# Performance work log

Hardware: AMD Instinct MI355X
Metric: run time of the kernel (lower is better)

## Reference

```python
import jax, jax.numpy as jnp
from jax import lax

D_MODEL = 1024
BATCH = 8
SEQ = 2048
DEPTH = 2

GRID_W = 64
CTX_LEN = 256
Q_BLOCK = 128
ROPE_THETA = 10000.0
EPS = 1e-6

GQA_HEADS = 8
GQA_KV_HEADS = 2
GQA_GROUP = GQA_HEADS // GQA_KV_HEADS
GQA_HEAD_DIM = 64
GQA_SCALE = GQA_HEAD_DIM ** -0.5
MLA_HEADS = 8
MLA_Q_RANK = 384
MLA_KV_RANK = 256
MLA_NOPE_DIM = 64
MLA_ROPE_DIM = 32
MLA_V_DIM = 64
MLA_SCALE = (MLA_NOPE_DIM + MLA_ROPE_DIM) ** -0.5
MLA_UQ_WIDTH = MLA_HEADS * (MLA_NOPE_DIM + MLA_ROPE_DIM)
MLA_UKV_WIDTH = MLA_HEADS * (MLA_NOPE_DIM + MLA_V_DIM)
FOURIER_GROUPS = 4
FOURIER_GROUP_DIM = 128
FOURIER_WIDTH = FOURIER_GROUPS * FOURIER_GROUP_DIM
N_BRANCH = 3
FFN_HIDDEN = -(-8 * D_MODEL // (3 * 256)) * 256

IN_WIDTHS = (
    GQA_HEADS * GQA_HEAD_DIM,
    GQA_KV_HEADS * GQA_HEAD_DIM,
    GQA_KV_HEADS * GQA_HEAD_DIM,
    MLA_Q_RANK,
    MLA_KV_RANK,
    MLA_ROPE_DIM,
    FOURIER_WIDTH,
    N_BRANCH * D_MODEL,
)
IN_WIDTH = sum(IN_WIDTHS)


def rms_norm(x, g):
    xf = x.astype(jnp.float32)
    y = xf * lax.rsqrt(jnp.mean(xf * xf, axis=-1, keepdims=True) + EPS)
    return (y * g.astype(jnp.float32)).astype(x.dtype)


def modulate(x, g, shift, scale):
    return rms_norm(x, g) * (1 + scale) + shift


def split_in(p):
    idx, acc = [], 0
    for w in IN_WIDTHS[:-1]:
        acc += w
        idx.append(acc)
    return jnp.split(p, idx, axis=-1)


def axial_rope_tables(rows, dim):
    row_id = jnp.repeat(jnp.arange(rows), GRID_W)
    col_id = jnp.tile(jnp.arange(GRID_W), rows)
    half = dim // 2
    freqs = ROPE_THETA ** (-jnp.arange(0, half, 2, dtype=jnp.float32) / half)

    def axis_angles(pos):
        ang = pos.astype(jnp.float32)[:, None] * freqs[None, :]
        return jnp.concatenate([ang, ang], axis=-1)

    ang = jnp.concatenate([axis_angles(row_id), axis_angles(col_id)], axis=-1)
    return jnp.cos(ang), jnp.sin(ang)


def apply_rope(x, cos, sin):
    dim = x.shape[-1]
    q = dim // 4
    xr = x.reshape(*x.shape[:-1], 2, 2, q)
    rot = jnp.concatenate([-xr[..., 1:2, :], xr[..., 0:1, :]], axis=-2).reshape(x.shape)
    out = x.astype(jnp.float32) * cos[None, :, None, :] + rot.astype(jnp.float32) * sin[None, :, None, :]
    return out.astype(x.dtype)


def attend(q, k, v, scale):
    B, N = q.shape[:2]
    nb = N // Q_BLOCK
    qb = jnp.moveaxis(q.reshape(B, nb, Q_BLOCK, *q.shape[2:]), 1, 0)

    def one_block(qblk):
        s = jnp.einsum('bqkgd,bmkd->bkgqm', qblk, k, preferred_element_type=jnp.float32) * scale
        p = jax.nn.softmax(s, axis=-1).astype(v.dtype)
        return jnp.einsum('bkgqm,bmke->bqkge', p, v)

    o = lax.map(one_block, qb)
    o = jnp.moveaxis(o, 0, 1)
    return o.reshape(B, N, -1)


def gqa_queries(pq, g_q, rope):
    B, N, _ = pq.shape
    q = rms_norm(pq.reshape(B, N, GQA_HEADS, GQA_HEAD_DIM), g_q)
    if rope is not None:
        q = apply_rope(q, *rope)
    return q.reshape(B, N, GQA_KV_HEADS, GQA_GROUP, GQA_HEAD_DIM)


def gqa_keys_values(pk, pv, g_k, rope):
    B, N, _ = pk.shape
    k = rms_norm(pk.reshape(B, N, GQA_KV_HEADS, GQA_HEAD_DIM), g_k)
    if rope is not None:
        k = apply_rope(k, *rope)
    v = pv.reshape(B, N, GQA_KV_HEADS, GQA_HEAD_DIM)
    return k, v


def mla_queries(pcq, g_cq, w_uq, g_qn, g_qr, rope):
    B, N, _ = pcq.shape
    q = (rms_norm(pcq, g_cq) @ w_uq).reshape(B, N, MLA_HEADS, MLA_NOPE_DIM + MLA_ROPE_DIM)
    qn = rms_norm(q[..., :MLA_NOPE_DIM], g_qn)
    qr = rms_norm(q[..., MLA_NOPE_DIM:], g_qr)
    if rope is not None:
        qr = apply_rope(qr, *rope)
    return jnp.concatenate([qn, qr], axis=-1)[:, :, :, None, :]


def mla_keys_values(pckv, pkr, g_ckv, w_ukv, g_kn, g_kr, rope):
    B, N, _ = pckv.shape
    kv = (rms_norm(pckv, g_ckv) @ w_ukv).reshape(B, N, MLA_HEADS, MLA_NOPE_DIM + MLA_V_DIM)
    kn = rms_norm(kv[..., :MLA_NOPE_DIM], g_kn)
    v = kv[..., MLA_NOPE_DIM:]
    kr = rms_norm(pkr, g_kr)[:, :, None, :]
    if rope is not None:
        kr = apply_rope(kr, *rope)
    k = jnp.concatenate([kn, jnp.broadcast_to(kr, (B, N, MLA_HEADS, MLA_ROPE_DIM))], axis=-1)
    return k, v


def fourier_mix(pf):
    B, N, _ = pf.shape
    f = pf.astype(jnp.float32).reshape(B, N, FOURIER_GROUPS, FOURIER_GROUP_DIM)
    f = jnp.fft.fft2(f, axes=(1, 3), norm="ortho").real
    return f.reshape(B, N, FOURIER_WIDTH).astype(pf.dtype)


def merge_branches(ya, yb, yc, pg, b_gate, w_br_a, w_br_b, w_br_c, w_out):
    B, N, _ = pg.shape
    g = jax.nn.sigmoid((pg + b_gate).astype(jnp.float32)).astype(ya.dtype)
    g = g.reshape(B, N, N_BRANCH, D_MODEL)
    m = g[:, :, 0] * (ya @ w_br_a) + g[:, :, 1] * (yb @ w_br_b) + g[:, :, 2] * (yc @ w_br_c)
    return m @ w_out


def swiglu(h, w_in, w_out):
    gate, up = jnp.split(h @ w_in, 2, axis=-1)
    return (jax.nn.silu(gate) * up) @ w_out


def setup_inputs(seed: int = 0) -> dict:
    key = jax.random.key(seed)
    ks = jax.random.split(key, 32)
    L, D = DEPTH, D_MODEL
    f32 = jnp.float32

    def w(k, shape, fan_in, gain=1.0):
        return jax.random.normal(k, shape, f32) * (gain * fan_in ** -0.5)

    def gain(k, shape):
        return 1.0 + 0.1 * jax.random.normal(k, shape, f32)

    def bias(k, shape):
        return 0.01 * jax.random.normal(k, shape, f32)

    return {
        "x": jax.random.normal(ks[0], (BATCH, SEQ, D), f32),
        "c": jax.random.normal(ks[1], (BATCH, D), f32),
        "ctx": jax.random.normal(ks[2], (BATCH, CTX_LEN, D), f32),
        "c_ctx": jax.random.normal(ks[3], (D,), f32),
        "w_mod": w(ks[4], (L, D, 6 * D), D, 0.5),
        "b_mod": bias(ks[5], (L, 6 * D)),
        "g_norm1": gain(ks[6], (L, D)),
        "g_norm2": gain(ks[7], (L, D)),
        "w_in": w(ks[8], (L, D, IN_WIDTH), D),
        "g_q_gqa": gain(ks[9], (L, GQA_HEAD_DIM)),
        "g_k_gqa": gain(ks[10], (L, GQA_HEAD_DIM)),
        "g_cq": gain(ks[11], (L, MLA_Q_RANK)),
        "g_ckv": gain(ks[12], (L, MLA_KV_RANK)),
        "w_uq": w(ks[13], (L, MLA_Q_RANK, MLA_UQ_WIDTH), MLA_Q_RANK),
        "w_ukv": w(ks[14], (L, MLA_KV_RANK, MLA_UKV_WIDTH), MLA_KV_RANK),
        "g_q_nope": gain(ks[15], (L, MLA_NOPE_DIM)),
        "g_k_nope": gain(ks[16], (L, MLA_NOPE_DIM)),
        "g_q_rope": gain(ks[17], (L, MLA_ROPE_DIM)),
        "g_k_rope": gain(ks[18], (L, MLA_ROPE_DIM)),
        "b_gate": bias(ks[19], (L, N_BRANCH * D)),
        "w_br_a": w(ks[20], (L, GQA_HEADS * GQA_HEAD_DIM, D), GQA_HEADS * GQA_HEAD_DIM),
        "w_br_b": w(ks[21], (L, MLA_HEADS * MLA_V_DIM, D), MLA_HEADS * MLA_V_DIM),
        "w_br_c": w(ks[22], (L, FOURIER_WIDTH, D), FOURIER_WIDTH),
        "w_out": w(ks[23], (L, D, D), D),
        "w_ffn_in": w(ks[24], (L, D, 2 * FFN_HIDDEN), D),
        "w_ffn_out": w(ks[25], (L, FFN_HIDDEN, D), FFN_HIDDEN),
    }


def reference(x, c, ctx, c_ctx, w_mod, b_mod, g_norm1, g_norm2, w_in, g_q_gqa, g_k_gqa,
              g_cq, g_ckv, w_uq, w_ukv, g_q_nope, g_k_nope, g_q_rope, g_k_rope, b_gate,
              w_br_a, w_br_b, w_br_c, w_out, w_ffn_in, w_ffn_out):
    B, N, D = x.shape
    ROWS = N // GRID_W
    rope_a = axial_rope_tables(ROWS, GQA_HEAD_DIM)
    rope_b = axial_rope_tables(ROWS, MLA_ROPE_DIM)
    silu_c = jax.nn.silu(c)
    silu_cc = jax.nn.silu(c_ctx)
    xc = ctx

    for l in range(DEPTH):
        last = l == DEPTH - 1
        mod = (silu_c @ w_mod[l] + b_mod[l])[:, None, :]
        mod_c = (silu_cc @ w_mod[l] + b_mod[l])[None, None, :]
        sh1, sc1, gt1, sh2, sc2, gt2 = jnp.split(mod, 6, axis=-1)
        csh1, csc1, cgt1, csh2, csc2, cgt2 = jnp.split(mod_c, 6, axis=-1)

        h = modulate(x, g_norm1[l], sh1, sc1)
        hc = modulate(xc, g_norm1[l], csh1, csc1)
        p_q, p_k, p_v, p_cq, p_ckv, p_kr, p_f, p_g = split_in(h @ w_in[l])
        c_q, c_k, c_v, c_cq, c_ckv, c_kr, c_f, c_g = split_in(hc @ w_in[l])

        kc_a, vc_a = gqa_keys_values(c_k, c_v, g_k_gqa[l], None)
        kc_b, vc_b = mla_keys_values(c_ckv, c_kr, g_ckv[l], w_ukv[l], g_k_nope[l], g_k_rope[l], None)

        q_a = gqa_queries(p_q, g_q_gqa[l], rope_a)
        k_a, v_a = gqa_keys_values(p_k, p_v, g_k_gqa[l], rope_a)
        ya = attend(q_a, jnp.concatenate([kc_a, k_a], axis=1),
                    jnp.concatenate([vc_a, v_a], axis=1), GQA_SCALE)
        q_b = mla_queries(p_cq, g_cq[l], w_uq[l], g_q_nope[l], g_q_rope[l], rope_b)
        k_b, v_b = mla_keys_values(p_ckv, p_kr, g_ckv[l], w_ukv[l], g_k_nope[l], g_k_rope[l], rope_b)
        yb = attend(q_b, jnp.concatenate([kc_b, k_b], axis=1),
                    jnp.concatenate([vc_b, v_b], axis=1), MLA_SCALE)
        yc = fourier_mix(p_f)

        x_new = x + gt1 * merge_branches(ya, yb, yc, p_g, b_gate[l], w_br_a[l], w_br_b[l],
                                         w_br_c[l], w_out[l])
        x_new = x_new + gt2 * swiglu(modulate(x_new, g_norm2[l], sh2, sc2), w_ffn_in[l], w_ffn_out[l])

        if not last:
            qc_a = gqa_queries(c_q, g_q_gqa[l], None)
            yca = attend(qc_a, kc_a, vc_a, GQA_SCALE)
            qc_b = mla_queries(c_cq, g_cq[l], w_uq[l], g_q_nope[l], g_q_rope[l], None)
            ycb = attend(qc_b, kc_b, vc_b, MLA_SCALE)
            ycc = fourier_mix(c_f)
            xc = xc + cgt1 * merge_branches(yca, ycb, ycc, c_g, b_gate[l], w_br_a[l], w_br_b[l],
                                            w_br_c[l], w_out[l])
            xc = xc + cgt2 * swiglu(modulate(xc, g_norm2[l], csh2, csc2), w_ffn_in[l], w_ffn_out[l])

        x = x_new

    return x
```

## Files before the change

kernel.hip:

```cpp
#include <hip/hip_runtime.h>
#include <hip/hip_cooperative_groups.h>
#include <cstdint>
#include <cstdio>
namespace cg = cooperative_groups;

#ifndef MK_MULTI
#define MK_MULTI 0
#endif

#define LAS __attribute__((address_space(3)))
typedef unsigned short bf16;
typedef short bf16x8 __attribute__((ext_vector_type(8)));
typedef short s16x4 __attribute__((ext_vector_type(4)));
typedef float f32x2 __attribute__((ext_vector_type(2)));
typedef float f32x4 __attribute__((ext_vector_type(4)));
typedef float f32x16 __attribute__((ext_vector_type(16)));
typedef unsigned u32x2 __attribute__((ext_vector_type(2)));
typedef unsigned u32x4 __attribute__((ext_vector_type(4)));
typedef __bf16 bf16x2_t __attribute__((ext_vector_type(2)));

constexpr int DM = 1024, NB = 8, SEQ = 2048, CTX = 256, NKEY = CTX + SEQ;
constexpr int ML = NB * SEQ, MC = NB * CTX, MT = ML + MC;
constexpr int INW = 5024, NINP = 5120;
constexpr int FFH = 2816;
// ... 609 lines not shown
        float sacc = 0.f;
#pragma unroll
        for (int r = 0; r < 16; ++r) { p0[r] = __builtin_amdgcn_exp2f(p0[r] - mrun); p1[r] = __builtin_amdgcn_exp2f(p1[r] - mrun); sacc += p0[r] + p1[r]; }
        l_reg += sacc;
        u32x4 w0, w1, w2, w3;
        w0 = (u32x4){cvtpk(p0[0], p0[1]), cvtpk(p0[2], p0[3]), cvtpk(p0[4], p0[5]), cvtpk(p0[6], p0[7])};
        w1 = (u32x4){cvtpk(p0[8], p0[9]), cvtpk(p0[10], p0[11]), cvtpk(p0[12], p0[13]), cvtpk(p0[14], p0[15])};
        w2 = (u32x4){cvtpk(p1[0], p1[1]), cvtpk(p1[2], p1[3]), cvtpk(p1[4], p1[5]), cvtpk(p1[6], p1[7])};
        w3 = (u32x4){cvtpk(p1[8], p1[9]), cvtpk(p1[10], p1[11]), cvtpk(p1[12], p1[13]), cvtpk(p1[14], p1[15])};
        pv(o, vb0 + buf * VSLOT, __builtin_bit_cast(bf16x8, w0), __builtin_bit_cast(bf16x8, w1), __builtin_bit_cast(bf16x8, w2), __builtin_bit_cast(bf16x8, w3));
    }
#undef DMA_TILE
    { auto rr = __builtin_amdgcn_permlane32_swap(__float_as_uint(l_reg), __float_as_uint(l_reg), false, false); l_reg = __uint_as_float(rr[0]) + __uint_as_float(rr[1]); }
    if (hi == 0) wsf[32 + r32] = l_reg;
    asm volatile("s_waitcnt lgkmcnt(0)" ::: "memory");
    float rli[16];
#pragma unroll
    for (int r = 0; r < 16; ++r) rli[r] = __builtin_amdgcn_rcpf(wsf[32 + crow(r, hi)]);
    LAS bf16* stg = (LAS bf16*)(shm + L_OST) + wid * 2048;
#pragma unroll
    for (int r = 0; r < 16; ++r) { const int orow = crow(r, hi);
#pragma unroll
        for (int d0 = 0; d0 < 2; ++d0) stg[orow * 64 + d0 * 32 + r32] = (bf16)(cvtpk(o[d0][r] * rli[r], 0.f) & 0xffffu); }
    asm volatile("s_waitcnt lgkmcnt(0)" ::: "memory");
    bf16* Ow = O + (size_t)(wid * 32) * po;
#pragma unroll
    for (int i = 0; i < 4; ++i) { const int row = i * 8 + (lane >> 3), ch = lane & 7; const u32x4 v = *(const LAS u32x4*)(stg + row * 64 + ch * 8); *(u32x4*)(Ow + (size_t)row * po + ch * 8) = v; }
    asm volatile("s_waitcnt lgkmcnt(0)" ::: "memory");
    __syncthreads();
}
}


#define RLX_AGENT __ATOMIC_RELAXED, __HIP_MEMORY_SCOPE_AGENT
#define XB_TMO      128
#define XB_XCNT(j)  (256  + 64 * (j))
#define XB_XSUB(j)  (1280 + 64 * (j))
#define XB_XGEN(j)  (2304 + 64 * (j))
#define XB_TOP      3328
#define XB_TOPGEN   3392
#define XCD_BAR_WORDS 3456
#define XB_SPIN_CAP (1u << 18)
__device__ __forceinline__ unsigned xb_ld(unsigned* p)              { return __hip_atomic_load(p, __ATOMIC_RELAXED, __HIP_MEMORY_SCOPE_AGENT); }
__device__ __forceinline__ unsigned xb_add(unsigned* p, unsigned v) { return __hip_atomic_fetch_add(p, v, __ATOMIC_RELAXED, __HIP_MEMORY_SCOPE_AGENT); }
__device__ __forceinline__ unsigned xb_xcc_id() { return (unsigned)__builtin_amdgcn_s_getreg((3 << 11) | 20) & 0xFu; }
#define XB_SPIN(cond, bar) do { unsigned _sp = 0; while (cond) { __builtin_amdgcn_s_sleep(1); \
    if ((++_sp & 255u) == 0u) { if (xb_ld(&(bar)[XB_TMO])) break; if (_sp > XB_SPIN_CAP) { atomicAdd(&(bar)[XB_TMO], 1u); break; } } } } while (0)
struct XcdBarrier { unsigned* bar; unsigned x; volatile LAS unsigned* st; };
__device__ __forceinline__ XcdBarrier xcd_barrier_post(unsigned* bar, volatile LAS unsigned* st) {
    XcdBarrier b; b.bar = bar; b.x = xb_xcc_id(); b.st = st;
    if (threadIdx.x == 0) (void)xb_add(&bar[XB_XCNT(b.x)], 1u);
    return b;
}
__device__ __forceinline__ void xcd_barrier_complete(unsigned* bar, unsigned x, unsigned& nloc, unsigned& nx) {
    const unsigned G = gridDim.x * gridDim.y * gridDim.z;
    unsigned sum, cnt, mine, sp = 0u;
    for (;;) {
        sum = 0u; cnt = 0u; mine = 0u;
#pragma unroll
        for (unsigned j = 0; j < 16; ++j) { const unsigned c = xb_ld(&bar[XB_XCNT(j)]); sum += c; cnt += (c > 0u) ? 1u : 0u; mine = (j == x) ? c : mine; }
        if (sum == G) break;
        __builtin_amdgcn_s_sleep(1);
        if ((++sp & 255u) == 0u) { if (xb_ld(&bar[XB_TMO])) break; if (sp > XB_SPIN_CAP) { atomicAdd(&bar[XB_TMO], 1u); break; } }
    }
    nloc = mine > 0u ? mine : 1u; nx = cnt > 0u ? cnt : 1u;
}
// ... 157 lines not shown
    run_xjob(F, base, kin(kp, 14) + (size_t)l * 256 * 1024, 1024, kin(kp, 12) + l * 256, (bf16*)(F.ws + O_WUKV), 256, 0, M_WUKV, 256, 1024);
    run_xjob(F, base, kin(kp, 20) + (size_t)l * 512 * 1024, 1024, nullptr, (bf16*)(F.ws + O_WBR), 1536, 0, M_NAT, 512, 1024);
    run_xjob(F, base, kin(kp, 21) + (size_t)l * 512 * 1024, 1024, nullptr, (bf16*)(F.ws + O_WBR), 1536, 512, M_NAT, 512, 1024);
    run_xjob(F, base, kin(kp, 22) + (size_t)l * 512 * 1024, 1024, nullptr, (bf16*)(F.ws + O_WBR), 1536, 1024, M_NAT, 512, 1024);
    run_xjob(F, base, kin(kp, 23) + (size_t)l * 1024 * 1024, 1024, nullptr, (bf16*)(F.ws + O_WOUT), 1024, 0, M_NAT, 1024, 1024);
}
__device__ __forceinline__ void convert_weights_ffn(const Ctx& F, KP kp, int l) {
    int base = 0;
    run_xjob(F, base, kin(kp, 24) + (size_t)l * 1024 * 2 * FFH, 2 * FFH, nullptr, (bf16*)(F.ws + O_WFI), 1024, 0, M_FFI, 1024, 2 * FFH);
    run_xjob(F, base, kin(kp, 25) + (size_t)l * FFH * 1024, 1024, nullptr, (bf16*)(F.ws + O_WFO), FFH, 0, M_NAT, FFH, 1024);
}

struct F1Sched {
    int nb_tok, G, c, row0, rows_per_b, nunits; const char* A; const char* PF;
    __device__ __forceinline__ bool next(int i, Unit& u) const {
        const long L = (long)i * G + c; if (L >= nunits) return false;
        const int j = (int)L % nb_tok, bg = (int)L / nb_tok, gch = bg & 3, b = bg >> 2;
        u.pm = b * 4 + gch; u.pn = j; u.kb = 0; u.A = A; u.B = PF + ((size_t)(row0 + b * rows_per_b + j * 256) * 512 + gch * 128) * 2; return true;
    }
};
struct F2Sched {
    int nM, G, c, row0, rows_per_b, nunits; const char* DN; const char* ZT; size_t K2;
    __device__ __forceinline__ bool next(int i, Unit& u) const {
        const long L = (long)i * G + c; if (L >= nunits) return false;
        const int pn = (int)L & 1, r = (int)L >> 1, pm = r % nM, b = r / nM;
        u.pm = (row0 + b * rows_per_b) / 256 + pm; u.pn = pn; u.kb = 0;
        u.A = DN + (size_t)pm * 256 * K2 * 2; u.B = ZT + ((size_t)b * 512 + pn * 256) * K2 * 2; return true;
    }
};

#ifndef DIAG_SUB
#define DIAG_SUB -1
#endif
#define SUB_ON(k) (DIAG_SUB < 0 || DIAG_SUB == (k))
#ifndef DIAG_PART
#define DIAG_PART 0xffff
#endif
#define PART_ON(b) ((DIAG_PART & (b)) != 0)
__global__ void __launch_bounds__(NTHR, 2) fwd_kernel(Args args) {
    extern __shared__ __attribute__((aligned(16))) unsigned char lds_raw[];
    const int c = (int)blockIdx.x, G = (int)gridDim.x;
#if !MK_MULTI
    cg::grid_group grid = cg::this_grid();
    if (threadIdx.x < 2) ((volatile LAS unsigned*)((LAS unsigned char*)lds_raw + LDS_MISC))[threadIdx.x] = 0u;
    __syncthreads();
    const XcdBarrier xbar = xcd_barrier_post((unsigned*)(*(unsigned char* const __attribute__((address_space(4)))*)((KP)__builtin_amdgcn_kernarg_segment_ptr() + 216) + O_CTL) + 1024, (volatile LAS unsigned*)((LAS unsigned char*)lds_raw + LDS_MISC));
#define GRID_SYNC(first) do { if (first) grid.sync(); else xcd_barrier(xbar); } while (0)
#else
#define GRID_SYNC(first) do {} while (0)
#endif
    for (int ph = args.ph_lo; ph < args.ph_hi; ++ph) {
        KP kp = (KP)__builtin_amdgcn_kernarg_segment_ptr(); asm volatile("" : "+s"(kp));
        int tid_ = threadIdx.x; asm volatile("" : "+v"(tid_));
        Ctx F; F.lds = (LAS unsigned char*)lds_raw; F.tid = tid_; F.lane = tid_ & 63; F.wave = __builtin_amdgcn_readfirstlane(tid_ >> 6);
        F.G = G; F.vcu = (G % 8 == 0) ? (c % 8) * (G / 8) + c / 8 : c;
        unsigned char* ws = kws(kp); F.ws = ws; float* const outp = kout(kp);
        const float* mod = (const float*)(ws + O_MOD);
        const float* ropeA = (const float*)(ws + O_ROPEA); const float* ropeB = (const float*)(ws + O_ROPEB);
        float* stat_cq = (float*)(ws + O_STATCQ); float* stat_ckv = (float*)(ws + O_STATCKV);
        bf16* HB = (bf16*)(ws + O_HB); bf16* PF = (bf16*)(ws + O_PF); bf16* QA = (bf16*)(ws + O_QA); bf16* QBN = (bf16*)(ws + O_QBN); bf16* QBR = (bf16*)(ws + O_QBR);
        bf16* CQ = (bf16*)(ws + O_CQ); bf16* CKV = (bf16*)(ws + O_CKV); bf16* KA = (bf16*)(ws + O_KA); bf16* VA = (bf16*)(ws + O_VA); bf16* KB = (bf16*)(ws + O_KB); bf16* VB = (bf16*)(ws + O_VB);
        bf16* GT = (bf16*)(ws + O_G); bf16* ACT = (bf16*)(ws + O_G); bf16* MB = HB; bf16* YC = PF;
        float* XC = (float*)(ws + O_XC);
        if (ph == 0) { if (SUB_ON(10))
            { mod_items(F, kp); table_items(F); convert_weights_main(F, kp, 0); }
        } else {
            const int l = (ph - 1) / 10, sub = (ph - 1) % 10;
            const bool L1 = (l == 1);
            const int nMt = L1 ? 64 : 72;
            const float* xin_lat = L1 ? outp : kin(kp, 0); const float* xin_ctx = L1 ? XC : kin(kp, 2);
            const float* mod_l = mod + (size_t)l * 9 * 6144;
            bf16* ZT = L1 ? (bf16*)(ws + O_ZT1) : (bf16*)outp; bf16* ZTC = (bf16*)outp + (size_t)8 * 512 * 4096;
            switch (sub) {
            case 0: if (SUB_ON(0)) {
                if (L1) convert_weights_main(F, kp, 1);
                norm_pass(F, xin_lat, xin_ctx, HB, kin(kp, 6) + l * 1024, mod_l, 0, MT);
            } break;
            case 1: if (SUB_ON(1)) {
                EpiIn E{QA, KA, VA, CQ, CKV, KB, PF, GT, stat_cq, stat_ckv, kin(kp, 9) + l * 64, kin(kp, 10) + l * 64, kin(kp, 18) + l * 32, kin(kp, 19) + l * 3072, ropeA, ropeB};
                const Gemm g{1024, 1024, 1024};
                RectSched S{L1 ? 64 : 72, 8, 0, G, c, 1, ~0ull, (const char*)HB, 0, 0, (const char*)(ws + O_WIN), (size_t)256 * 1024 * 2, (size_t)256 * 1024 * 2, 0};
                pg8::gemm_phase(F.lds, g, S, E);
                if (L1) { RectSched S2{8, 3, 64, G, c, 1, 0x542ull, (const char*)HB, 0, 0, (const char*)(ws + O_WIN), (size_t)256 * 1024 * 2, (size_t)256 * 1024 * 2, 0};
                    pg8::gemm_phase(F.lds, g, S2, E); }
            } break;
            case 2: if (SUB_ON(2)) {
                if (PART_ON(1)) { EpiUq E{QBN, QBR, stat_cq, kin(kp, 15) + l * 64, kin(kp, 17) + l * 32, ropeB}; const Gemm g{384, 384, 384};
                  RectSched S{L1 ? 64 : 72, 3, 0, G, c, 1, ~0ull, (const char*)CQ, 0, 0, (const char*)(ws + O_WUQ), (size_t)256 * 384 * 2, (size_t)256 * 384 * 2, 0};
                  pg8::gemm_phase(F.lds, g, S, E); }
                if (PART_ON(2)) { EpiUkv E{KB, VB, stat_ckv, kin(kp, 16) + l * 64}; const Gemm g{256, 256, 256};
                  RectSched S{72, 4, 0, G, c, 1, ~0ull, (const char*)CKV, 0, 0, (const char*)(ws + O_WUKV), (size_t)256 * 256 * 2, (size_t)256 * 256 * 2, 0};
                  pg8::gemm_phase(F.lds, g, S, E); }
                if (PART_ON(4)) { EpiF1 E{ZT, 2048}; const Gemm g{128, 512, 128};
                  F1Sched S{8, G, c, 0, 2048, 256, (const char*)(ws + O_DFTC), (const char*)PF};
                  pg8::gemm_phase(F.lds, g, S, E); }
                if (PART_ON(8) && !L1) { EpiF1 E{ZTC, 256}; const Gemm g{128, 512, 128};
                  F1Sched S{1, G, c, ML, 256, 32, (const char*)(ws + O_DFTC), (const char*)PF};
                  pg8::gemm_phase(F.lds, g, S, E); }
            } break;
            case 3: if (SUB_ON(3)) {
                LAS unsigned char* shm = F.lds;
                for (int i = 0;; ++i) {
                    const int L = i * G + c; if (L >= 512) break; const int qb = L & 7, h = (L >> 3) & 7, b = L >> 6;
                    const size_t row0 = (size_t)b * SEQ + qb * 256; const size_t key0 = (size_t)b * NKEY;
                    att::attn_unit<64>(QA + row0 * 512 + h * 64, 512, nullptr, 0, KA + key0 * 128 + (h >> 2) * 64, 128, VA + key0 * 128 + (h >> 2) * 64, 128, QA + row0 * 512 + h * 64, 512, NKEY / 64, shm);
                }
                for (int i = 0;; ++i) {
                    const int L = i * G + c; if (L >= 512) break; const int qb = L & 7, h = (L >> 3) & 7, b = L >> 6;
                    const size_t row0 = (size_t)b * SEQ + qb * 256; const size_t key0 = (size_t)b * NKEY;
                    att::attn_unit<96>(QBN + row0 * 512 + h * 64, 512, QBR + row0 * 256 + h * 32, 256, KB + key0 * 768 + h * 96, 768, VB + key0 * 512 + h * 64, 512, QBN + row0 * 512 + h * 64, 512, NKEY / 64, shm);
                }
                if (!L1) {
                    for (int i = 0;; ++i) {
                        const int L = i * G + c; if (L >= 128) break; const int h = L & 7, b = (L >> 3) & 7; const bool mla = L >= 64;
                        const size_t row0 = (size_t)ML + b * CTX; const size_t key0 = (size_t)b * NKEY;
                        if (!mla) att::attn_unit<64>(QA + row0 * 512 + h * 64, 512, nullptr, 0, KA + key0 * 128 + (h >> 2) * 64, 128, VA + key0 * 128 + (h >> 2) * 64, 128, QA + row0 * 512 + h * 64, 512, CTX / 64, shm);
                        else att::attn_unit<96>(QBN + row0 * 512 + h * 64, 512, QBR + row0 * 256 + h * 32, 256, KB + key0 * 768 + h * 96, 768, VB + key0 * 512 + h * 64, 512, QBN + row0 * 512 + h * 64, 512, CTX / 64, shm);
                    }
                }
                { EpiStore E{YC, 512}; const Gemm g{4096, 4096, 4096};
                  F2Sched S{8, G, (c + 128) % G, 0, 2048, 128, (const char*)(ws + O_DN), (const char*)ZT, 4096};
                  pg8::gemm_phase(F.lds, g, S, E); }
                if (!L1) { EpiStore E{YC, 512}; const Gemm g{512, 512, 512};
                  F2Sched S{1, G, c, ML, 256, 16, (const char*)(ws + O_DN256), (const char*)ZTC, 512};
                  pg8::gemm_phase(F.lds, g, S, E); }
            } break;
            case 4: if (SUB_ON(4)) {
                EpiIn E{QA, KA, VA, CQ, CKV, KB, PF, GT, stat_cq, stat_ckv, kin(kp, 9) + l * 64, kin(kp, 10) + l * 64, kin(kp, 18) + l * 32, kin(kp, 19) + l * 3072, ropeA, ropeB};
                const Gemm g{1024, 1024, 1024};
                RectSched S{nMt, 12, 0, G, c, 1, ~0ull, (const char*)HB, 0, 0, (const char*)(ws + O_WIN) + (size_t)8 * 256 * 1024 * 2, (size_t)256 * 1024 * 2, (size_t)256 * 1024 * 2, 0};
                struct PnShift { RectSched s; __device__ __forceinline__ bool next(int i, Unit& u) const { if (!s.next(i, u)) return false; u.pn += 8; return true; } } S8{S};
                pg8::gemm_phase(F.lds, g, S8, E);
            } break;
            case 5: if (SUB_ON(5)) {
                EpiMerge E{GT, MB}; const Gemm g{512, 1536, 512};
                RectSched S{nMt, 4, 0, G, c, 3, ~0ull, (const char*)QA, (size_t)((const char*)QBN - (const char*)QA), (size_t)((const char*)YC - (const char*)QA), (const char*)(ws + O_WBR), (size_t)256 * 512 * 2, (size_t)256 * 1536 * 2, (size_t)512 * 2};
                pg8::gemm_phase(F.lds, g, S, E);
            } break;
            case 6: if (SUB_ON(6)) {
                EpiRes E{xin_lat, xin_ctx, outp, XC, mod_l + 2048}; const Gemm g{1024, 1024, 1024};
                RectSched S{nMt, 4, 0, G, c, 1, ~0ull, (const char*)MB, 0, 0, (const char*)(ws + O_WOUT), (size_t)256 * 1024 * 2, (size_t)256 * 1024 * 2, 0};
                pg8::gemm_phase(F.lds, g, S, E);
            } break;
            case 7: if (SUB_ON(7)) {
                convert_weights_ffn(F, kp, l);
                norm_pass(F, outp, XC, HB, kin(kp, 7) + l * 1024, mod_l, 3072, L1 ? ML : MT);
            } break;
            case 8: if (SUB_ON(8)) {
                EpiSwiglu E{ACT}; const Gemm g{1024, 1024, 1024};
                RectSched S{nMt, 22, 0, G, c, 1, ~0ull, (const char*)HB, 0, 0, (const char*)(ws + O_WFI), (size_t)256 * 1024 * 2, (size_t)256 * 1024 * 2, 0};
                pg8::gemm_phase(F.lds, g, S, E);
            } break;
            case 9: if (SUB_ON(9)) {
                EpiRes E{outp, XC, outp, XC, mod_l + 5120}; const Gemm g{FFH, FFH, FFH};
                RectSched S{nMt, 4, 0, G, c, 1, ~0ull, (const char*)ACT, 0, 0, (const char*)(ws + O_WFO), (size_t)256 * FFH * 2, (size_t)256 * FFH * 2, 0};
                pg8::gemm_phase(F.lds, g, S, E);
            } break;
            }
        }
        if (ph + 1 < args.ph_hi) { GRID_SYNC(ph == 0); }
    }
}

extern "C" void kernel_launch(void* const* d_in, const int* in_sizes, int n_in, void* d_out, int out_size, void* d_ws, size_t ws_size, hipStream_t stream) {
    static int grid = 0;
    if (grid == 0) {
        if (n_in != 26 || out_size != ML * DM || ws_size < O_END) { fprintf(stderr, "kernel_launch: unexpected shapes (n_in %d out %d ws %zu)\n", n_in, out_size, ws_size); grid = -1; return; }
        int dev = 0, cus = 0, per_cu = 0;
        hipGetDevice(&dev); hipDeviceGetAttribute(&cus, hipDeviceAttributeMultiprocessorCount, dev);
        if (hipFuncSetAttribute((const void*)fwd_kernel, hipFuncAttributeMaxDynamicSharedMemorySize, LDS_BYTES) != hipSuccess) { fprintf(stderr, "kernel_launch: hipFuncSetAttribute failed\n"); grid = -1; return; }
        hipOccupancyMaxActiveBlocksPerMultiprocessor(&per_cu, (const void*)fwd_kernel, NTHR, LDS_BYTES);
        if (per_cu < 1) { fprintf(stderr, "kernel_launch: occupancy query says %d blocks/CU\n", per_cu); per_cu = 1; }
        (void)hipGetLastError();
        grid = cus;
        if (grid > 256) grid = 256;
    }
    if (grid < 0) return;
    (void)hipMemsetAsync((char*)d_ws + O_CTL, 0, CTL_ZERO_BYTES, stream);
    Args a{};
    for (int i = 0; i < 26; ++i) a.in[i] = (const float*)d_in[i];
    a.out = (float*)d_out; a.ws = (unsigned char*)d_ws;
#if MK_MULTI
    for (int ph = 0; ph < NPHASE; ++ph) { a.ph_lo = ph; a.ph_hi = ph + 1; hipLaunchKernelGGL(fwd_kernel, dim3(grid), dim3(NTHR), LDS_BYTES, stream, a); }
#else
// ... 7 lines not shown
```

Baseline: 2.864 ms.

## Add software-pipelined GQA attention kernel with threshold-based lazy softmax rescale

Adds a dedicated 64-dim GQA attention routine that streams K and V tiles into a three-slot LDS ring via global_load_lds DMA. It interleaves the QK^T MFMAs of one tile with the PV MFMAs and exp of the previous tile, and only rescales the running max when it rises past a threshold. The GQA attention calls for latent and context queries now use this routine instead of the generic one. It also adds TIME_REP/PART diagnostic repeat loops, which are off by default. The goal is to hide memory latency and softmax work behind the matrix ops; the costs are more complex scheduling and a lazy-rescale threshold that could affect numerics.

Measured after the change: 2.833 ms. Within noise of the previous version (-1.1%).

```diff
diff --git a/kernel.hip b/kernel.hip
--- a/kernel.hip
+++ b/kernel.hip
@@ -665,6 +665,179 @@
 }
 
 
+namespace att64 {
+using att::crow;
+constexpr int NSLOT = 3, SLOTB = 8192;
+constexpr int LDS_K = 0, LDS_V = NSLOT * SLOTB, LDS_WS = 2 * NSLOT * SLOTB, LDS_OST = LDS_WS + NWAVES * 64 * 4, LDS_BYTES_ = LDS_OST + NWAVES * 4096;
+#define SBAR() __builtin_amdgcn_sched_barrier(0)
+__device__ __forceinline__ void glds16(const void* gsrc, unsigned lds_dst) { unsigned keep;
+    asm volatile("s_mov_b32 %0, m0\n\ts_mov_b32 m0, %2\n\ts_nop 0\n\tglobal_load_lds_dwordx4 %1, off\n\ts_mov_b32 m0, %0" : "=&s"(keep) : "v"(gsrc), "s"(lds_dst) : "memory"); }
+__device__ __forceinline__ float max3f(float a, float b, float c) { float r; asm("v_max3_f32 %0, %1, %2, %3" : "=v"(r) : "v"(a), "v"(b), "v"(c)); return r; }
+__device__ __forceinline__ float max2f(float a, float b) { float r; asm("v_max_f32_e32 %0, %1, %2" : "=v"(r) : "v"(a), "v"(b)); return r; }
+__device__ __forceinline__ float fadd_s(float a, float b) { float r; asm("v_add_f32_e32 %0, %1, %2" : "=v"(r) : "v"(a), "v"(b)); return r; }
+__device__ __forceinline__ float fsub_s(float a, float b) { float r; asm("v_sub_f32_e32 %0, %1, %2" : "=v"(r) : "v"(a), "v"(b)); return r; }
+#define WAIT_BAR(N) asm volatile("s_waitcnt vmcnt(" #N ") lgkmcnt(0)\n\ts_barrier" ::: "memory")
+__device__ __forceinline__ void qkt(f32x16& p0, f32x16& p1, const char* Kslot, const bf16x8* qr, const f32x16& negm, int r32, int hi) {
+    const char* kb = Kslot + hi * 1024 + r32 * 16;
+#pragma unroll
+    for (int d0 = 0; d0 < 4; ++d0) {
+        const bf16x8 b0 = *reinterpret_cast<const bf16x8*>(kb + d0 * 2048);
+        const bf16x8 b1 = *reinterpret_cast<const bf16x8*>(kb + d0 * 2048 + 512);
+        if (d0 == 0) { p0 = __builtin_amdgcn_mfma_f32_32x32x16_bf16(b0, qr[0], negm, 0, 0, 0); p1 = __builtin_amdgcn_mfma_f32_32x32x16_bf16(b1, qr[0], negm, 0, 0, 0); }
+        else { p0 = __builtin_amdgcn_mfma_f32_32x32x16_bf16(b0, qr[d0], p0, 0, 0, 0); p1 = __builtin_amdgcn_mfma_f32_32x32x16_bf16(b1, qr[d0], p1, 0, 0, 0); } }
+}
+typedef __attribute__((address_space(3))) const char* lds_cptr;
+typedef short v4i16_t __attribute__((ext_vector_type(4)));
+__device__ __forceinline__ void kload8(bf16x8* kf, lds_cptr kp) {
+    kf[0] = *(const LAS bf16x8*)(kp);        kf[1] = *(const LAS bf16x8*)(kp + 512);
+    kf[2] = *(const LAS bf16x8*)(kp + 2048); kf[3] = *(const LAS bf16x8*)(kp + 2560);
+    kf[4] = *(const LAS bf16x8*)(kp + 4096); kf[5] = *(const LAS bf16x8*)(kp + 4608);
+    kf[6] = *(const LAS bf16x8*)(kp + 6144); kf[7] = *(const LAS bf16x8*)(kp + 6656);
+}
+__device__ __forceinline__ void kload2(bf16x8* kf, lds_cptr kp, int j) { kf[2 * j] = *(const LAS bf16x8*)(kp + j * 2048); kf[2 * j + 1] = *(const LAS bf16x8*)(kp + j * 2048 + 512); }
+__device__ __forceinline__ s16x4 vtr(lds_cptr p) { return __builtin_bit_cast(s16x4, __builtin_amdgcn_ds_read_tr16_b64_v4i16((LAS v4i16_t*)p)); }
+__device__ __forceinline__ float rowmax(const f32x16& p0, const f32x16& p1) {
+    float a = max3f(p0[0], p0[1], p1[0]), b = max3f(p0[2], p0[3], p1[1]); a = max3f(a, p1[2], p1[3]);
+#pragma unroll
+    for (int r = 4; r < 16; r += 4) { a = max3f(a, p0[r], p0[r + 1]); b = max3f(b, p0[r + 2], p0[r + 3]); a = max3f(a, p1[r], p1[r + 1]); b = max3f(b, p1[r + 2], p1[r + 3]); }
+    const float m = max2f(a, b);
+    auto rr = __builtin_amdgcn_permlane32_swap(__float_as_uint(m), __float_as_uint(m), false, false);
+    return max2f(__uint_as_float(rr[0]), __uint_as_float(rr[1]));
+}
+template <int THRL>
+__device__ __forceinline__ void attn_unit(const bf16* Q, int pq, const bf16* __restrict__ Kh, const bf16* __restrict__ Vh, int pkv, bf16* O, int po, int NT, char* shm) {
+    int tid = threadIdx.x; asm volatile("" : "+v"(tid));
+    const int lane = tid & 63, r32 = lane & 31, hi = lane >> 5; const int wid = __builtin_amdgcn_readfirstlane(tid >> 6);
+    const bf16* Qw = Q + (size_t)(wid * 32) * pq;
+    const unsigned lds0 = (unsigned)(uintptr_t)shm;
+    float* wsf = (float*)(shm + LDS_WS) + wid * 64;
+    const bf16* ksrc = Kh + (size_t)lane * pkv + wid * 8;
+    const bf16* vsrc = Vh + (size_t)(16 * (wid & 3) + (lane >> 2)) * pkv + (wid >> 2) * 32 + (lane & 3) * 8;
+    const unsigned kdst = lds0 + LDS_K + wid * 1024, vdst = lds0 + LDS_V + wid * 1024;
+#define DMA_K(t, slot) glds16(ksrc + (size_t)(t) * 64 * pkv, (unsigned)__builtin_amdgcn_readfirstlane(kdst + (slot)))
+#define DMA_V(t, slot) glds16(vsrc + (size_t)(t) * 64 * pkv, (unsigned)__builtin_amdgcn_readfirstlane(vdst + (slot)))
+    const int vb0 = (int)(lds0 + LDS_V) + ((lane >> 4) & 1) * 32 + (lane & 3) * 8 + (4 * hi + ((lane & 15) >> 2)) * 64;
+    const char* Kbase = shm + LDS_K; bf16x8 kf[8];
+    const lds_cptr shm3 = (lds_cptr)shm; const lds_cptr kp0 = shm3 + LDS_K + hi * 1024 + r32 * 16; const lds_cptr vp0 = shm3 + LDS_V + ((lane >> 4) & 1) * 32 + (lane & 3) * 8 + (4 * hi + ((lane & 15) >> 2)) * 64;
+    DMA_K(0, 0); DMA_V(0, 0); DMA_K(1, SLOTB);
+    bf16x8 qr[4];
+#pragma unroll
+    for (int d0 = 0; d0 < 4; ++d0) qr[d0] = *reinterpret_cast<const bf16x8*>(&Qw[(size_t)r32 * pq + d0 * 16 + hi * 8]);
+    float mhat = 0.f, l_reg = 0.f; f32x16 o[2]; o[0] = f32x16{}; o[1] = f32x16{}; f32x16 negm = f32x16{}; asm volatile("" : "+v"(negm));
+    bool resc = false;
+#define START(P0, P1) do { const float rm = rowmax(P0, P1); resc = false; \
+    { const float dl = rm; mhat = fadd_s(mhat, dl); \
+      _Pragma("unroll") for (int r = 0; r < 16; ++r) { P0[r] = fsub_s(P0[r], dl); P1[r] = fsub_s(P1[r], dl); } \
+      _Pragma("unroll") for (int r = 0; r < 16; ++r) negm[r] = -mhat; asm volatile("" : "+v"(negm)); } \
+    _Pragma("unroll") for (int r = 0; r < 16; ++r) P0[r] = __builtin_amdgcn_exp2f(P0[r]); } while (0)
+#define RESC() do { if (resc) { asm volatile("s_waitcnt lgkmcnt(0)" ::: "memory"); \
+      _Pragma("unroll") for (int d_ = 0; d_ < 2; ++d_) _Pragma("unroll") for (int r = 0; r < 16; ++r) o[d_][r] *= wsf[crow(r, hi)]; } } while (0)
+    f32x16 pA0, pA1, pB0, pB1;
+    int sl_prev = 0, sl_cur = 0, sl_next = SLOTB;
+#define ROT() do { sl_prev = sl_cur; sl_cur = sl_next; sl_next = (sl_next == (NSLOT - 1) * SLOTB) ? 0 : sl_next + SLOTB; } while (0)
+    DMA_K(2, 2 * SLOTB);
+    WAIT_BAR(3);
+    qkt(pA0, pA1, Kbase, qr, negm, r32, hi); asm volatile("s_nop 15\n\ts_nop 7" : "+v"(pA0), "+v"(pA1));
+    START(pA0, pA1);
+    _Pragma("unroll") for (int r = 0; r < 16; ++r) pA1[r] = __builtin_amdgcn_exp2f(pA1[r]);
+    WAIT_BAR(0);
+    DMA_K(3, 0); DMA_V(1, SLOTB);
+    ROT();
+    kload8(kf, kp0 + sl_cur);
+    WAIT_BAR(2);
+    s16x4 vlo[8], vhi[8]; u32x4 pw0, pw1, pw2, pw3;
+#define PKW(P, B) cvtpk(P[B], P[B + 1])
+#define PAF(k) __builtin_bit_cast(bf16x8, pw##k)
+#define VFR(i) (bf16x8){vlo[i][0], vlo[i][1], vlo[i][2], vlo[i][3], vhi[i][0], vhi[i][1], vhi[i][2], vhi[i][3]}
+#define PIN(x) asm volatile("" : "+v"(x))
+#define MX3(a, b, c) __builtin_fmaxf(__builtin_fmaxf((a), (b)), (c))
+#define GAPA(MF, A0, A1, A2, A3, W0, W1, PW) do { MF; sacc += A0; sacc += A1; sacc += A2; sacc += A3; PIN(sacc); W0; W1; PIN(PW); SBAR(); } while (0)
+#define EX(v) __builtin_amdgcn_exp2f(v)
+#define GAPB(MF, X, B) do { MF; X[B] = EX(X[B]); X[B + 1] = EX(X[B + 1]); X[B + 2] = EX(X[B + 2]); X[B + 3] = EX(X[B + 3]); PIN(X); SBAR(); } while (0)
+#define VRD(i) do { vlo[i] = vtr(vp_ + (((i) >> 2) * 4096 + ((i) & 3) * 1024)); vhi[i] = vtr(vp_ + (((i) >> 2) * 4096 + ((i) & 3) * 1024 + 512)); } while (0)
+#define KRD(G, j) do { if (G) { kload2(kf, kp0 + sl_next, j); SBAR(); } } while (0)
+#define STEP(C0, C1, P0, P1, t, GK, GV, GL) do { SBAR(); \
+    const lds_cptr vp_ = vp0 + sl_prev; \
+    VRD(0); SBAR(); float sacc = (P0[0] + P0[1]); \
+    GAPA(C0 = __builtin_amdgcn_mfma_f32_32x32x16_bf16(kf[0], qr[0], negm, 0, 0, 0), P0[2], P0[3], P0[4], P0[5],     pw0[0] = PKW(P0, 0), pw0[1] = PKW(P0, 2), pw0); \
+    VRD(4); SBAR(); GAPA(C1 = __builtin_amdgcn_mfma_f32_32x32x16_bf16(kf[1], qr[0], negm, 0, 0, 0), P0[6], P0[7], P0[8], P0[9],     pw0[2] = PKW(P0, 4), pw0[3] = PKW(P0, 6), pw0); \
+    VRD(1); SBAR(); GAPA(C0 = __builtin_amdgcn_mfma_f32_32x32x16_bf16(kf[2], qr[1], C0, 0, 0, 0),   P0[10], P0[11], P0[12], P0[13], pw1[0] = PKW(P0, 8), pw1[1] = PKW(P0, 10), pw1); \
+    VRD(5); SBAR(); GAPA(C1 = __builtin_amdgcn_mfma_f32_32x32x16_bf16(kf[3], qr[1], C1, 0, 0, 0),   P0[14], P0[15], P1[0], P1[1],   pw1[2] = PKW(P0, 12), pw1[3] = PKW(P0, 14), pw1); \
+    VRD(2); SBAR(); GAPA(C0 = __builtin_amdgcn_mfma_f32_32x32x16_bf16(kf[4], qr[2], C0, 0, 0, 0),   P1[2], P1[3], P1[4], P1[5],     pw2[0] = PKW(P1, 0), pw2[1] = PKW(P1, 2), pw2); \
+    VRD(6); SBAR(); GAPA(C1 = __builtin_amdgcn_mfma_f32_32x32x16_bf16(kf[5], qr[2], C1, 0, 0, 0),   P1[6], P1[7], P1[8], P1[9],     pw2[2] = PKW(P1, 4), pw2[3] = PKW(P1, 6), pw2); \
+    VRD(3); SBAR(); GAPA(C0 = __builtin_amdgcn_mfma_f32_32x32x16_bf16(kf[6], qr[3], C0, 0, 0, 0),   P1[10], P1[11], P1[12], P1[13], pw3[0] = PKW(P1, 8), pw3[1] = PKW(P1, 10), pw3); \
+    VRD(7); SBAR(); GAPA(C1 = __builtin_amdgcn_mfma_f32_32x32x16_bf16(kf[7], qr[3], C1, 0, 0, 0),   P1[14], P1[15], 0.f, 0.f,       pw3[2] = PKW(P1, 12), pw3[3] = PKW(P1, 14), pw3); \
+    l_reg += sacc; \
+    if (GK) { DMA_K((t) + 3, sl_cur); } if (GV) { DMA_V((t) + 1, sl_next); } \
+    { float a = MX3(C0[0], C0[1], C1[0]), b = MX3(C0[2], C0[3], C1[1]); a = MX3(a, C1[2], C1[3]); \
+      _Pragma("unroll") for (int r = 4; r < 16; r += 4) { a = MX3(a, C0[r], C0[r + 1]); b = MX3(b, C0[r + 2], C0[r + 3]); a = MX3(a, C1[r], C1[r + 1]); b = MX3(b, C1[r + 2], C1[r + 3]); } \
+      float rm = __builtin_fmaxf(a, b); { auto rr = __builtin_amdgcn_permlane32_swap(__float_as_uint(rm), __float_as_uint(rm), false, false); rm = __builtin_fmaxf(__uint_as_float(rr[0]), __uint_as_float(rr[1])); } \
+      resc = false; \
+      if (__builtin_expect(__any(rm > (float)THRL), 0)) { const float dl = __builtin_fmaxf(rm, 0.f); mhat += dl; \
+        _Pragma("unroll") for (int r = 0; r < 16; ++r) { C0[r] -= dl; C1[r] -= dl; } \
+        _Pragma("unroll") for (int r = 0; r < 16; ++r) negm[r] = -mhat; asm volatile("" : "+v"(negm)); \
+        const float f = __builtin_amdgcn_exp2f(-dl); l_reg *= f; if (hi == 0) wsf[r32] = f; resc = true; } } \
+    SBAR(); \
+    GAPB(o[0] = __builtin_amdgcn_mfma_f32_32x32x16_bf16(PAF(0), VFR(0), o[0], 0, 0, 0), C0, 0); \
+    GAPB(o[1] = __builtin_amdgcn_mfma_f32_32x32x16_bf16(PAF(0), VFR(4), o[1], 0, 0, 0), C0, 4); \
+    KRD(GL, 0); GAPB(o[0] = __builtin_amdgcn_mfma_f32_32x32x16_bf16(PAF(1), VFR(1), o[0], 0, 0, 0), C0, 8); \
+    KRD(GL, 1); GAPB(o[1] = __builtin_amdgcn_mfma_f32_32x32x16_bf16(PAF(1), VFR(5), o[1], 0, 0, 0), C0, 12); \
+    KRD(GL, 2); GAPB(o[0] = __builtin_amdgcn_mfma_f32_32x32x16_bf16(PAF(2), VFR(2), o[0], 0, 0, 0), C1, 0); \
+    KRD(GL, 3); GAPB(o[1] = __builtin_amdgcn_mfma_f32_32x32x16_bf16(PAF(2), VFR(6), o[1], 0, 0, 0), C1, 4); \
+    GAPB(o[0] = __builtin_amdgcn_mfma_f32_32x32x16_bf16(PAF(3), VFR(3), o[0], 0, 0, 0), C1, 8); \
+    GAPB(o[1] = __builtin_amdgcn_mfma_f32_32x32x16_bf16(PAF(3), VFR(7), o[1], 0, 0, 0), C1, 12); \
+    } while (0)
+    int t = 1;
+    for (; t + 5 < NT; t += 2) {
+        STEP(pB0, pB1, pA0, pA1, t, true, true, true);     WAIT_BAR(2); RESC(); ROT();
+        STEP(pA0, pA1, pB0, pB1, t + 1, true, true, true); WAIT_BAR(2); RESC(); ROT();
+    }
+#define ENDW(tt) do { if ((tt) + 3 < NT) { WAIT_BAR(2); } else if ((tt) + 2 < NT) { WAIT_BAR(1); } else { WAIT_BAR(0); } } while (0)
+    for (; t + 1 < NT; t += 2) {
+        STEP(pB0, pB1, pA0, pA1, t, (t + 3 < NT), (t + 1 < NT), (t + 1 < NT));     ENDW(t);     RESC(); ROT();
+        STEP(pA0, pA1, pB0, pB1, t + 1, (t + 4 < NT), (t + 2 < NT), (t + 2 < NT)); ENDW(t + 1); RESC(); ROT();
+    }
+    STEP(pB0, pB1, pA0, pA1, NT - 1, false, false, false); RESC();
+    { float sacc = pB0[0] + pB0[1]; _Pragma("unroll") for (int r = 2; r < 16; ++r) sacc += pB0[r]; _Pragma("unroll") for (int r = 0; r < 16; ++r) sacc += pB1[r]; l_reg += sacc;
+      pw0 = (u32x4){PKW(pB0, 0), PKW(pB0, 2), PKW(pB0, 4), PKW(pB0, 6)}; pw1 = (u32x4){PKW(pB0, 8), PKW(pB0, 10), PKW(pB0, 12), PKW(pB0, 14)}; pw2 = (u32x4){PKW(pB1, 0), PKW(pB1, 2), PKW(pB1, 4), PKW(pB1, 6)}; pw3 = (u32x4){PKW(pB1, 8), PKW(pB1, 10), PKW(pB1, 12), PKW(pB1, 14)};
+      SBAR(); att::pv(o, vb0 + sl_cur, PAF(0), PAF(1), PAF(2), PAF(3)); }
+#undef PKW
+#undef PAF
+#undef VFR
+#undef PIN
+#undef MX3
+#undef GAPA
+#undef GAPB
+#undef EX
+#undef VRD
+#undef KRD
+#undef STEP
+#undef ENDW
+    { auto rr = __builtin_amdgcn_permlane32_swap(__float_as_uint(l_reg), __float_as_uint(l_reg), false, false); l_reg = __uint_as_float(rr[0]) + __uint_as_float(rr[1]); }
+    if (hi == 0) wsf[32 + r32] = l_reg; asm volatile("s_waitcnt lgkmcnt(0)" ::: "memory");
+    float rli[16];
+#pragma unroll
+    for (int r = 0; r < 16; ++r) rli[r] = __builtin_amdgcn_rcpf(wsf[32 + crow(r, hi)]);
+    bf16* Ow = O + (size_t)(wid * 32) * po;
+    { bf16* stg = (bf16*)(shm + LDS_OST) + wid * 2048;
+#pragma unroll
+      for (int r = 0; r < 16; ++r) { const int orow = crow(r, hi);
+#pragma unroll
+        for (int d0 = 0; d0 < 2; ++d0) stg[orow * 64 + d0 * 32 + r32] = (bf16)(cvtpk(o[d0][r] * rli[r], 0.f) & 0xffffu); }
+      asm volatile("s_waitcnt lgkmcnt(0)" ::: "memory");
+#pragma unroll
+      for (int i = 0; i < 4; ++i) { const int row = i * 8 + (lane >> 3), ch = lane & 7; const u32x4 v = *(const u32x4*)(stg + row * 64 + ch * 8); *(u32x4*)(Ow + (size_t)row * po + ch * 8) = v; } }
+    asm volatile("s_waitcnt lgkmcnt(0)\n\ts_barrier" ::: "memory");
+#undef DMA_K
+#undef DMA_V
+#undef START
+#undef RESC
+#undef ROT
+}
+#undef SBAR
+#undef WAIT_BAR
+}
+
 #define RLX_AGENT __ATOMIC_RELAXED, __HIP_MEMORY_SCOPE_AGENT
 #define XB_TMO      128
 #define XB_XCNT(j)  (256  + 64 * (j))
@@ -888,6 +1061,10 @@
 #ifndef DIAG_SUB
 #define DIAG_SUB -1
 #endif
+#ifndef TIME_REP
+#define TIME_REP 0
+#endif
+#define REP(b) ((TIME_REP & (b)) ? 2 : 1)
 #define SUB_ON(k) (DIAG_SUB < 0 || DIAG_SUB == (k))
 #ifndef DIAG_PART
 #define DIAG_PART 0xffff
@@ -919,7 +1096,7 @@
         bf16* GT = (bf16*)(ws + O_G); bf16* ACT = (bf16*)(ws + O_G); bf16* MB = HB; bf16* YC = PF;
         float* XC = (float*)(ws + O_XC);
         if (ph == 0) { if (SUB_ON(10))
-            { mod_items(F, kp); table_items(F); convert_weights_main(F, kp, 0); }
+            for (int rep_ = 0; rep_ < REP(1); ++rep_) { mod_items(F, kp); table_items(F); convert_weights_main(F, kp, 0); }
         } else {
             const int l = (ph - 1) / 10, sub = (ph - 1) % 10;
             const bool L1 = (l == 1);
@@ -930,7 +1107,7 @@
             switch (sub) {
             case 0: if (SUB_ON(0)) {
                 if (L1) convert_weights_main(F, kp, 1);
-                norm_pass(F, xin_lat, xin_ctx, HB, kin(kp, 6) + l * 1024, mod_l, 0, MT);
+                for (int rep_ = 0; rep_ < REP(2); ++rep_) norm_pass(F, xin_lat, xin_ctx, HB, kin(kp, 6) + l * 1024, mod_l, 0, MT);
             } break;
             case 1: if (SUB_ON(1)) {
                 EpiIn E{QA, KA, VA, CQ, CKV, KB, PF, GT, stat_cq, stat_ckv, kin(kp, 9) + l * 64, kin(kp, 10) + l * 64, kin(kp, 18) + l * 32, kin(kp, 19) + l * 3072, ropeA, ropeB};
@@ -941,25 +1118,35 @@
                     pg8::gemm_phase(F.lds, g, S2, E); }
             } break;
             case 2: if (SUB_ON(2)) {
-                if (PART_ON(1)) { EpiUq E{QBN, QBR, stat_cq, kin(kp, 15) + l * 64, kin(kp, 17) + l * 32, ropeB}; const Gemm g{384, 384, 384};
+                for (int rep_ = 0; rep_ < REP(4); ++rep_) { EpiUq E{QBN, QBR, stat_cq, kin(kp, 15) + l * 64, kin(kp, 17) + l * 32, ropeB}; const Gemm g{384, 384, 384};
                   RectSched S{L1 ? 64 : 72, 3, 0, G, c, 1, ~0ull, (const char*)CQ, 0, 0, (const char*)(ws + O_WUQ), (size_t)256 * 384 * 2, (size_t)256 * 384 * 2, 0};
                   pg8::gemm_phase(F.lds, g, S, E); }
-                if (PART_ON(2)) { EpiUkv E{KB, VB, stat_ckv, kin(kp, 16) + l * 64}; const Gemm g{256, 256, 256};
+                for (int rep_ = 0; rep_ < REP(8); ++rep_) { EpiUkv E{KB, VB, stat_ckv, kin(kp, 16) + l * 64}; const Gemm g{256, 256, 256};
                   RectSched S{72, 4, 0, G, c, 1, ~0ull, (const char*)CKV, 0, 0, (const char*)(ws + O_WUKV), (size_t)256 * 256 * 2, (size_t)256 * 256 * 2, 0};
                   pg8::gemm_phase(F.lds, g, S, E); }
-                if (PART_ON(4)) { EpiF1 E{ZT, 2048}; const Gemm g{128, 512, 128};
+                for (int rep_ = 0; rep_ < REP(16); ++rep_) { EpiF1 E{ZT, 2048}; const Gemm g{128, 512, 128};
                   F1Sched S{8, G, c, 0, 2048, 256, (const char*)(ws + O_DFTC), (const char*)PF};
                   pg8::gemm_phase(F.lds, g, S, E); }
-                if (PART_ON(8) && !L1) { EpiF1 E{ZTC, 256}; const Gemm g{128, 512, 128};
+                if (!L1) { EpiF1 E{ZTC, 256}; const Gemm g{128, 512, 128};
                   F1Sched S{1, G, c, ML, 256, 32, (const char*)(ws + O_DFTC), (const char*)PF};
                   pg8::gemm_phase(F.lds, g, S, E); }
             } break;
             case 3: if (SUB_ON(3)) {
                 LAS unsigned char* shm = F.lds;
+                if (TIME_REP & 32) for (int i = 0;; ++i) {
+                    const int L = i * G + c; if (L >= 512) break; const int qb = L & 7, h = (L >> 3) & 7, b = L >> 6;
+                    const size_t row0 = (size_t)b * SEQ + qb * 256; const size_t key0 = (size_t)b * NKEY;
+                    att64::attn_unit<8>(QA + row0 * 512 + h * 64, 512, KA + key0 * 128 + (h >> 2) * 64, VA + key0 * 128 + (h >> 2) * 64, 128, CQ + row0 * 512 + h * 64, 512, NKEY / 64, (char*)lds_raw);
+                }
+                if (TIME_REP & 64) for (int i = 0;; ++i) {
+                    const int L = i * G + c; if (L >= 512) break; const int qb = L & 7, h = (L >> 3) & 7, b = L >> 6;
+                    const size_t row0 = (size_t)b * SEQ + qb * 256; const size_t key0 = (size_t)b * NKEY;
+                    att::attn_unit<96>(QBN + row0 * 512 + h * 64, 512, QBR + row0 * 256 + h * 32, 256, KB + key0 * 768 + h * 96, 768, VB + key0 * 512 + h * 64, 512, CQ + row0 * 512 + h * 64, 512, NKEY / 64, shm);
+                }
                 for (int i = 0;; ++i) {
                     const int L = i * G + c; if (L >= 512) break; const int qb = L & 7, h = (L >> 3) & 7, b = L >> 6;
                     const size_t row0 = (size_t)b * SEQ + qb * 256; const size_t key0 = (size_t)b * NKEY;
-                    att::attn_unit<64>(QA + row0 * 512 + h * 64, 512, nullptr, 0, KA + key0 * 128 + (h >> 2) * 64, 128, VA + key0 * 128 + (h >> 2) * 64, 128, QA + row0 * 512 + h * 64, 512, NKEY / 64, shm);
+                    att64::attn_unit<8>(QA + row0 * 512 + h * 64, 512, KA + key0 * 128 + (h >> 2) * 64, VA + key0 * 128 + (h >> 2) * 64, 128, QA + row0 * 512 + h * 64, 512, NKEY / 64, (char*)lds_raw);
                 }
                 for (int i = 0;; ++i) {
                     const int L = i * G + c; if (L >= 512) break; const int qb = L & 7, h = (L >> 3) & 7, b = L >> 6;
@@ -970,11 +1157,11 @@
                     for (int i = 0;; ++i) {
                         const int L = i * G + c; if (L >= 128) break; const int h = L & 7, b = (L >> 3) & 7; const bool mla = L >= 64;
                         const size_t row0 = (size_t)ML + b * CTX; const size_t key0 = (size_t)b * NKEY;
-                        if (!mla) att::attn_unit<64>(QA + row0 * 512 + h * 64, 512, nullptr, 0, KA + key0 * 128 + (h >> 2) * 64, 128, VA + key0 * 128 + (h >> 2) * 64, 128, QA + row0 * 512 + h * 64, 512, CTX / 64, shm);
+                        if (!mla) att64::attn_unit<8>(QA + row0 * 512 + h * 64, 512, KA + key0 * 128 + (h >> 2) * 64, VA + key0 * 128 + (h >> 2) * 64, 128, QA + row0 * 512 + h * 64, 512, CTX / 64, (char*)lds_raw);
                         else att::attn_unit<96>(QBN + row0 * 512 + h * 64, 512, QBR + row0 * 256 + h * 32, 256, KB + key0 * 768 + h * 96, 768, VB + key0 * 512 + h * 64, 512, QBN + row0 * 512 + h * 64, 512, CTX / 64, shm);
                     }
                 }
-                { EpiStore E{YC, 512}; const Gemm g{4096, 4096, 4096};
+                for (int rep_ = 0; rep_ < REP(128); ++rep_) { EpiStore E{YC, 512}; const Gemm g{4096, 4096, 4096};
                   F2Sched S{8, G, (c + 128) % G, 0, 2048, 128, (const char*)(ws + O_DN), (const char*)ZT, 4096};
                   pg8::gemm_phase(F.lds, g, S, E); }
                 if (!L1) { EpiStore E{YC, 512}; const Gemm g{512, 512, 512};
@@ -986,12 +1173,12 @@
                 const Gemm g{1024, 1024, 1024};
                 RectSched S{nMt, 12, 0, G, c, 1, ~0ull, (const char*)HB, 0, 0, (const char*)(ws + O_WIN) + (size_t)8 * 256 * 1024 * 2, (size_t)256 * 1024 * 2, (size_t)256 * 1024 * 2, 0};
                 struct PnShift { RectSched s; __device__ __forceinline__ bool next(int i, Unit& u) const { if (!s.next(i, u)) return false; u.pn += 8; return true; } } S8{S};
-                pg8::gemm_phase(F.lds, g, S8, E);
+                for (int rep_ = 0; rep_ < REP(256); ++rep_) pg8::gemm_phase(F.lds, g, S8, E);
             } break;
             case 5: if (SUB_ON(5)) {
-                EpiMerge E{GT, MB}; const Gemm g{512, 1536, 512};
+                for (int rep_ = 0; rep_ < REP(512); ++rep_) { EpiMerge E{GT, MB}; const Gemm g{512, 1536, 512};
                 RectSched S{nMt, 4, 0, G, c, 3, ~0ull, (const char*)QA, (size_t)((const char*)QBN - (const char*)QA), (size_t)((const char*)YC - (const char*)QA), (const char*)(ws + O_WBR), (size_t)256 * 512 * 2, (size_t)256 * 1536 * 2, (size_t)512 * 2};
-                pg8::gemm_phase(F.lds, g, S, E);
+                pg8::gemm_phase(F.lds, g, S, E); }
             } break;
             case 6: if (SUB_ON(6)) {
                 EpiRes E{xin_lat, xin_ctx, outp, XC, mod_l + 2048}; const Gemm g{1024, 1024, 1024};
@@ -999,13 +1186,13 @@
                 pg8::gemm_phase(F.lds, g, S, E);
             } break;
             case 7: if (SUB_ON(7)) {
-                convert_weights_ffn(F, kp, l);
-                norm_pass(F, outp, XC, HB, kin(kp, 7) + l * 1024, mod_l, 3072, L1 ? ML : MT);
+                for (int rep_ = 0; rep_ < REP(1024); ++rep_) convert_weights_ffn(F, kp, l);
+                for (int rep_ = 0; rep_ < REP(2048); ++rep_) norm_pass(F, outp, XC, HB, kin(kp, 7) + l * 1024, mod_l, 3072, L1 ? ML : MT);
             } break;
             case 8: if (SUB_ON(8)) {
-                EpiSwiglu E{ACT}; const Gemm g{1024, 1024, 1024};
+                for (int rep_ = 0; rep_ < REP(4096); ++rep_) { EpiSwiglu E{ACT}; const Gemm g{1024, 1024, 1024};
                 RectSched S{nMt, 22, 0, G, c, 1, ~0ull, (const char*)HB, 0, 0, (const char*)(ws + O_WFI), (size_t)256 * 1024 * 2, (size_t)256 * 1024 * 2, 0};
-                pg8::gemm_phase(F.lds, g, S, E);
+                pg8::gemm_phase(F.lds, g, S, E); }
             } break;
             case 9: if (SUB_ON(9)) {
                 EpiRes E{outp, XC, outp, XC, mod_l + 5120}; const Gemm g{FFH, FFH, FFH};
```
